# Performance work log

Measured on AMD Instinct MI355X. Metric: run time of the kernel, lower is better.

The kernel has to match this reference:

```python
"""Hybrid bidirectional encoder trunk: 2 interleaved layers with sandwich RMSNorm.

Layer 0: differential attention (two ALiBi-biased softmax maps per head, difference weighted
by a learned lambda, per-head RMSNorm, scale 1 - lambda_init). Layer 1: bidirectional RetNet
retention in chunkwise-recurrent form (forward and backward scans with separate multi-scale
decays, summed), per-head GroupNorm and swish output gate. Each layer is followed by a dense
squared-ReLU MLP. Sandwich norm: x += RMSNorm_post(sublayer(RMSNorm_pre(x))).

Inputs : x_prompt (BATCH, SEQ, D_MODEL), x_sample (DEC_BATCH, DEC_SEQ, D_MODEL), weights.
Outputs: (y_prompt (BATCH, SEQ, D_MODEL), y_sample (DEC_BATCH, DEC_SEQ, D_MODEL)).
"""
import math
import jax, jax.numpy as jnp
from jax import lax
import numpy as np

D_MODEL = 1024
BATCH = 32
SEQ = 2048
DEPTH = 2
DEC_BATCH = 16
DEC_SEQ = 4096

N_MIXERS = 2
EPS = 1e-6
D_FF = 4 * D_MODEL
DA_HEADS = 8
DA_HEAD_DIM = D_MODEL // DA_HEADS // 2
DA_V_DIM = 2 * DA_HEAD_DIM
Q_BLOCK = 128
RET_HEADS = 4
RET_QK_DIM = D_MODEL // RET_HEADS
RET_V_DIM = 2 * D_MODEL // RET_HEADS
RET_CHUNK = 128


F32 = jnp.float32


def rms_norm(x, g):
    xf = x.astype(F32)
    y = xf * lax.rsqrt(jnp.mean(xf * xf, axis=-1, keepdims=True) + EPS)
    return (y * g.astype(F32)).astype(x.dtype)


def alibi_slopes(n):
    return jnp.asarray(np.array([2.0 ** (-8.0 * (h + 1) / n) for h in range(n)], dtype=np.float32))


def lambda_init_fn(layer_idx):
    return 0.8 - 0.6 * math.exp(-0.3 * layer_idx)


def diff_attention(x, w_in, w_out, lq1, lk1, lq2, lk2, g_sub, layer_idx):
    B, S, _ = x.shape
    H, d = DA_HEADS, DA_HEAD_DIM
    qkv = x @ w_in
    q, k, v = jnp.split(qkv, [H * 2 * d, 2 * H * 2 * d], axis=-1)
    q = q.reshape(B, S, H, 2, d) * (d ** -0.5)
    k = k.reshape(B, S, H, 2, d)
    v = v.reshape(B, S, H, DA_V_DIM)
    lam_init = lambda_init_fn(layer_idx)
    lam = (jnp.exp(jnp.sum(lq1.astype(F32) * lk1.astype(F32)))
           - jnp.exp(jnp.sum(lq2.astype(F32) * lk2.astype(F32))) + lam_init)
    slopes = alibi_slopes(H)
    kpos = jnp.arange(S, dtype=F32)
    nq = S // Q_BLOCK
    qb = q.reshape(B, nq, Q_BLOCK, H, 2, d).transpose(1, 0, 2, 3, 4, 5)

    def block(args):
        q_blk, bi = args
        qpos = (bi * Q_BLOCK + jnp.arange(Q_BLOCK)).astype(F32)
        bias = -slopes[:, None, None] * jnp.abs(qpos[:, None] - kpos[None, :])
        s = jnp.einsum('bqhcd,bkhcd->bhcqk', q_blk, k).astype(F32) + bias[None, :, None]
        p = jax.nn.softmax(s, axis=-1)
        w = p[:, :, 0] - lam * p[:, :, 1]
        return jnp.einsum('bhqk,bkhe->bqhe', w.astype(v.dtype), v)

    o = lax.map(block, (qb, jnp.arange(nq)))
    o = o.transpose(1, 0, 2, 3, 4).reshape(B, S, H, DA_V_DIM)
    o = rms_norm(o, g_sub) * (1.0 - lam_init)
    return o.reshape(B, S, H * DA_V_DIM) @ w_out


def retention_scan(q, k, v, log_gamma):
    """Chunkwise-recurrent forward retention. q,k (B,S,H,dk), v (B,S,H,dv) float32; log_gamma (H,)."""
    B, S, H, dk = q.shape
    dv = v.shape[-1]
    C = RET_CHUNK
    N = S // C
    q = q.reshape(B, N, C, H, dk)
    k = k.reshape(B, N, C, H, dk)
    v = v.reshape(B, N, C, H, dv)
    idx = jnp.arange(C, dtype=F32)
    diff = idx[:, None] - idx[None, :]
    dmask = jnp.where(diff[None] >= 0,
                      jnp.exp(jnp.maximum(diff, 0.0)[None] * log_gamma[:, None, None]), 0.0)
    inner = jnp.einsum('bnihd,bnjhd->bnhij', q, k) * dmask[None, None]
    y_inner = jnp.einsum('bnhij,bnjhe->bnihe', inner, v)
    q_dec = q * jnp.exp((idx[:, None] + 1.0) * log_gamma[None, :])[:, :, None]
    k_dec = k * jnp.exp((C - 1.0 - idx)[:, None] * log_gamma[None, :])[:, :, None]
    chunk_decay = jnp.exp(C * log_gamma)[None, :, None, None]

    def step(state, xs):
        qn, kn, vn = xs
        y = jnp.einsum('bihd,bhde->bihe', qn, state)
        state = state * chunk_decay + jnp.einsum('bjhd,bjhe->bhde', kn, vn)
        return state, y

    init = jnp.zeros((B, H, dk, dv), F32)
    _, y_cross = lax.scan(step, init, (q_dec.swapaxes(0, 1), k_dec.swapaxes(0, 1), v.swapaxes(0, 1)))
    y = y_inner + y_cross.swapaxes(0, 1)
    return y.reshape(B, S, H, dv)


def retention(x, w_in, w_out, decay_fwd, decay_bwd, gn_w, gn_b):
    B, S, _ = x.shape
    H, dk, dv = RET_HEADS, RET_QK_DIM, RET_V_DIM
    proj = x @ w_in
    q, k, v, g = jnp.split(proj, [H * dk, 2 * H * dk, 2 * H * dk + H * dv], axis=-1)
    q = q.reshape(B, S, H, dk).astype(F32) * (dk ** -0.5)
    k = k.reshape(B, S, H, dk).astype(F32)
    v = v.reshape(B, S, H, dv).astype(F32)
    lg_f = jnp.log1p(-jnp.exp(decay_fwd.astype(F32)))
    lg_b = jnp.log1p(-jnp.exp(decay_bwd.astype(F32)))
    y_f = retention_scan(q, k, v, lg_f)
    y_b = retention_scan(q[:, ::-1], k[:, ::-1], v[:, ::-1], lg_b)[:, ::-1]
    y = y_f + y_b
    mu = jnp.mean(y, axis=-1, keepdims=True)
    yc = y - mu
    y = yc * lax.rsqrt(jnp.mean(yc * yc, axis=-1, keepdims=True) + EPS)
    y = y.reshape(B, S, H * dv) * gn_w.astype(F32) + gn_b.astype(F32)
    out = jax.nn.silu(g.astype(F32)) * y
    return out.astype(x.dtype) @ w_out


def squared_relu_mlp(x, w1, w2):
    return jnp.square(jax.nn.relu(x @ w1)) @ w2


def encoder_layer(x, layer_idx, norms, mixer_params, ffn_params):
    g_pre_mix, g_post_mix, g_pre_ffn, g_post_ffn = norms
    h = rms_norm(x, g_pre_mix)
    if layer_idx % N_MIXERS == 0:
        m = diff_attention(h, *mixer_params, layer_idx=layer_idx)
    else:
        m = retention(h, *mixer_params)
    x = x + rms_norm(m, g_post_mix)
    f = squared_relu_mlp(rms_norm(x, g_pre_ffn), *ffn_params)
    return x + rms_norm(f, g_post_ffn)


def setup_inputs(seed: int = 0) -> dict:
    key = jax.random.key(seed)
    ks = iter(jax.random.split(key, 48))

    def nrm(shape, scale):
        return jax.random.normal(next(ks), shape, F32) * scale

    def gain(n):
        return 1.0 + nrm((n,), 0.02)

    H_da, H_r = DA_HEADS, RET_HEADS
    ret_in = 2 * H_r * RET_QK_DIM + 2 * H_r * RET_V_DIM
    base_decay = (-5.0 - jnp.arange(H_r, dtype=F32)) * math.log(2.0)
    d = {}
    d['x_prompt'] = nrm((BATCH, SEQ, D_MODEL), 1.0)
    d['x_sample'] = nrm((DEC_BATCH, DEC_SEQ, D_MODEL), 1.0)
    d['l0_norm_pre_mix'] = gain(D_MODEL)
    d['l0_norm_post_mix'] = gain(D_MODEL)
    d['l0_norm_pre_ffn'] = gain(D_MODEL)
    d['l0_norm_post_ffn'] = gain(D_MODEL)
    d['l0_da_w_in'] = nrm((D_MODEL, 3 * H_da * 2 * DA_HEAD_DIM), D_MODEL ** -0.5)
    d['l0_da_w_out'] = nrm((H_da * DA_V_DIM, D_MODEL), (H_da * DA_V_DIM) ** -0.5)
    d['l0_da_lambda_q1'] = nrm((DA_HEAD_DIM,), 0.1)
    d['l0_da_lambda_k1'] = nrm((DA_HEAD_DIM,), 0.1)
    d['l0_da_lambda_q2'] = nrm((DA_HEAD_DIM,), 0.1)
    d['l0_da_lambda_k2'] = nrm((DA_HEAD_DIM,), 0.1)
    d['l0_da_subln'] = gain(DA_V_DIM)
    d['l0_ffn_w1'] = nrm((D_MODEL, D_FF), D_MODEL ** -0.5)
    d['l0_ffn_w2'] = nrm((D_FF, D_MODEL), D_FF ** -0.5)
    d['l1_norm_pre_mix'] = gain(D_MODEL)
    d['l1_norm_post_mix'] = gain(D_MODEL)
    d['l1_norm_pre_ffn'] = gain(D_MODEL)
    d['l1_norm_post_ffn'] = gain(D_MODEL)
    d['l1_ret_w_in'] = nrm((D_MODEL, ret_in), D_MODEL ** -0.5)
    d['l1_ret_w_out'] = nrm((H_r * RET_V_DIM, D_MODEL), (H_r * RET_V_DIM) ** -0.5)
    d['l1_ret_decay_fwd'] = base_decay + nrm((H_r,), 0.05)
    d['l1_ret_decay_bwd'] = base_decay + nrm((H_r,), 0.05)
    d['l1_ret_gn_w'] = gain(H_r * RET_V_DIM)
    d['l1_ret_gn_b'] = nrm((H_r * RET_V_DIM,), 0.02)
    d['l1_ffn_w1'] = nrm((D_MODEL, D_FF), D_MODEL ** -0.5)
    d['l1_ffn_w2'] = nrm((D_FF, D_MODEL), D_FF ** -0.5)
    return d


def reference(x_prompt, x_sample,
              l0_norm_pre_mix, l0_norm_post_mix, l0_norm_pre_ffn, l0_norm_post_ffn,
              l0_da_w_in, l0_da_w_out, l0_da_lambda_q1, l0_da_lambda_k1,
              l0_da_lambda_q2, l0_da_lambda_k2, l0_da_subln, l0_ffn_w1, l0_ffn_w2,
              l1_norm_pre_mix, l1_norm_post_mix, l1_norm_pre_ffn, l1_norm_post_ffn,
              l1_ret_w_in, l1_ret_w_out, l1_ret_decay_fwd, l1_ret_decay_bwd,
              l1_ret_gn_w, l1_ret_gn_b, l1_ffn_w1, l1_ffn_w2):
    layers = [
        ((l0_norm_pre_mix, l0_norm_post_mix, l0_norm_pre_ffn, l0_norm_post_ffn),
         (l0_da_w_in, l0_da_w_out, l0_da_lambda_q1, l0_da_lambda_k1,
          l0_da_lambda_q2, l0_da_lambda_k2, l0_da_subln),
         (l0_ffn_w1, l0_ffn_w2)),
        ((l1_norm_pre_mix, l1_norm_post_mix, l1_norm_pre_ffn, l1_norm_post_ffn),
         (l1_ret_w_in, l1_ret_w_out, l1_ret_decay_fwd, l1_ret_decay_bwd,
          l1_ret_gn_w, l1_ret_gn_b),
         (l1_ffn_w1, l1_ffn_w2)),
    ]

    def trunk(x):
        for i in range(DEPTH):
            norms, mixer_params, ffn_params = layers[i]
            x = encoder_layer(x, i, norms, mixer_params, ffn_params)
        return x

    y_prompt = trunk(x_prompt)
    y_sample = trunk(x_sample)
    return (y_prompt, y_sample)
```

## Files before the change

kernel.hip:

```cpp
#include <hip/hip_runtime.h>
#include <hip/hip_cooperative_groups.h>
#include <cstdio>
namespace cg = cooperative_groups;

#define LAS __attribute__((address_space(3)))
#define DI __device__ __forceinline__
typedef unsigned short bf16_t;
typedef short bf16x8 __attribute__((ext_vector_type(8)));
typedef short s16x4 __attribute__((ext_vector_type(4)));
typedef float f32x4 __attribute__((ext_vector_type(4)));
typedef float f32x16 __attribute__((ext_vector_type(16)));
typedef unsigned u32x4 __attribute__((ext_vector_type(4)));
typedef unsigned u32x2 __attribute__((ext_vector_type(2)));

constexpr int TG = 32768;
constexpr int NGROUPS = 2;
constexpr int NPH = 18;
constexpr int LDS_BYTES = 153600;
constexpr float EPS = 1e-6f;
#ifndef PM
#define PM 63
#endif

constexpr size_t WT_IN0 = 0, WT_OUT0 = 6291456, WT_W10 = 8388608, WT_W20 = 16777216, WT_IN1 = 25165824, WT_OUT1 = 37748736,
                 WT_W11 = 41943040, WT_W21 = 50331648, HALF_BASE = 58720256, HALF_STRIDE = 469762048, BUF_A = 0, BUF_Y = 67108864, BUF_BIG = 201326592, WS_BAR = 998244352, WS_NORM = 998244352 + 256, WS_END = 998244352 + 256 + 16384;

struct Params {
    const float* in[27];
    float* out;
    unsigned char* ws;
    int ph_lo, ph_hi;
};

DI unsigned cvtpk(float lo, float hi) { unsigned r; asm volatile("v_cvt_pk_bf16_f32 %0, %1, %2" : "=v"(r) : "v"(lo), "v"(hi)); return r; }
DI float bf2f(unsigned short b) { return __uint_as_float(((unsigned)b) << 16); }
DI float bflo(unsigned w) { return __uint_as_float(w << 16); }
DI float bfhi(unsigned w) { return __uint_as_float(w & 0xffff0000u); }
DI float wave_sum(float v) {
#pragma unroll
    for (int o = 32; o; o >>= 1) v += __shfl_xor(v, o);
    return v;
}
DI int opaque_tid() { int t = threadIdx.x; asm volatile("" : "+v"(t)); return t; }
DI int crow(int r, int hi) { return (r & 3) + 8 * (r >> 2) + 4 * hi; }

namespace pg8 {
constexpr int BM = 256, BK = 64, HALF = 128, HTB = HALF * BK * 2, STAGE_BYTES = 8 * HTB, NXCD = 8, WGM = 8;
DI int lds_byte(int r, int c) { const int st = (r >> 4) * 2 + (c >> 5), rr = r & 15, cc = c & 31, ob = rr * 64 + cc * 2; return st * 1024 + (ob ^ (((ob >> 9) & 1) << 5)); }
DI void stage_rc(int b, int& R, int& C) { const int st = b / 1024, sb = b % 1024, swz = sb ^ (((sb >> 9) & 1) << 5); R = (st >> 1) * 16 + swz / 64; C = (st & 1) * 32 + (swz % 64) / 2; }
DI int perm32(int rho) { const int n = rho >> 4, i = rho & 15; return 8 * (i >> 2) + 4 * n + (i & 3); }
struct Unit { int pm, pn; };
struct Gemm { const bf16_t* A; const bf16_t* Bt; int M, N, K; };
struct StaticOrder {
    int nM, nN, nwg, G, c;
    DI void init(int M, int N, int G_, int c_) { nM = M / BM; nN = N / BM; nwg = nM * nN; G = G_; c = c_; }
    DI bool next(int i, Unit& u) const {
        const long L = (long)i * G + c; if (L >= nwg) return false;
        int wgid = (int)L; { const int q = nwg / NXCD, r = nwg % NXCD, xcd = wgid % NXCD, off = wgid / NXCD; wgid = (xcd < r ? xcd * (q + 1) : r * (q + 1) + (xcd - r) * q) + off; }
        const int nig = WGM * nN, gid = wgid / nig, fm = gid * WGM, gsz = (nM - fm) < WGM ? (nM - fm) : WGM;
        u.pm = fm + ((wgid % nig) % gsz); u.pn = (wgid % nig) / gsz; return true;
    }
};
struct EpiBf16R {
    static constexpr bool PERM = true;
    bf16_t* O; int ldc; int act;
    DI void operator()(const f32x4 (&acc)[2][2][4][2], const Unit& u, int wr, int wc, int fr, int fq) const {
        const int row0 = u.pm * BM + wr * 64 + fr; const int col0 = u.pn * BM + wc * 32 + 8 * fq;
#pragma unroll
        for (int ai = 0; ai < 2; ++ai)
#pragma unroll
            for (int m = 0; m < 4; ++m) { bf16_t* rowp = O + (size_t)(row0 + ai * HALF + m * 16) * ldc + col0;
#pragma unroll
                for (int bj = 0; bj < 2; ++bj) { f32x4 v0 = acc[ai][bj][m][0], v1 = acc[ai][bj][m][1];
                    if (act) {
#pragma unroll
                        for (int j = 0; j < 4; ++j) { float a = fmaxf(v0[j], 0.f), b = fmaxf(v1[j], 0.f); v0[j] = a * a; v1[j] = b * b; } }
                    u32x4 w; w.x = cvtpk(v0[0], v0[1]); w.y = cvtpk(v0[2], v0[3]); w.z = cvtpk(v1[0], v1[1]); w.w = cvtpk(v1[2], v1[3]);
                    *(u32x4*)(rowp + bj * HALF) = w; } }
    }
};

template <class Epi, class Sched>
DI void gemm_phase(LAS unsigned char* lds, const Gemm g, const Sched& S, const Epi& E) {
    const int tid = opaque_tid(), wid = __builtin_amdgcn_readfirstlane(tid >> 6), lane = tid & 63, wr = wid >> 2, wc = wid & 3, fr = lane & 15, fq = lane >> 4;
    const int K = g.K, nt = K / BK;
    unsigned voffA[2], voffB[2];
#pragma unroll
    for (int i = 0; i < 2; ++i) { int R, C; stage_rc(tid * 16 + i * 8192, R, C); const int Rb = Epi::PERM ? ((R & ~31) + perm32(R & 31)) : R;
        voffA[i] = (unsigned)(R * K + C) * 2u; voffB[i] = (unsigned)(Rb * K + C) * 2u; }
    const size_t kstep = (size_t)(BK * 2);
    const size_t hstep = (size_t)HALF * K * 2;
    const size_t tstep = 2 * hstep;
    const unsigned ldsw = (unsigned)wid * 1024u;
    const int aoff = lds_byte(wr * 64 + fr, fq * 8), boff = lds_byte(wc * 32 + fr, fq * 8);
#define PG8_SA(b, h) (((b) * 2 + (h)) * HTB)
#define PG8_SB(b, h) ((4 + (b) * 2 + (h)) * HTB)
#define PG8_STAGE(bufoff, gbase, voff) do { _Pragma("unroll") for (int _i = 0; _i < 2; ++_i) \
        __builtin_amdgcn_global_load_lds((const unsigned*)((const char*)(gbase) + (voff)[_i]), (LAS unsigned*)(lds + (bufoff) + ldsw + _i * 8192), 16, 0, 0); } while (0)
#define PG8_LDA(dst, b, h) do { _Pragma("unroll") for (int m = 0; m < 4; ++m) _Pragma("unroll") for (int k = 0; k < 2; ++k) dst[m][k] = *(const LAS bf16x8*)(lds + PG8_SA(b, h) + aoff + m * 2048 + k * 1024); } while (0)
#define PG8_LDB(dst, b, h) do { _Pragma("unroll") for (int n = 0; n < 2; ++n) _Pragma("unroll") for (int k = 0; k < 2; ++k) dst[n][k] = *(const LAS bf16x8*)(lds + PG8_SB(b, h) + boff + n * 2048 + k * 1024); } while (0)
#define PG8_MMA(ai, bj, At, Bt) do { __builtin_amdgcn_s_setprio(1); _Pragma("unroll") for (int m = 0; m < 4; ++m) _Pragma("unroll") for (int n = 0; n < 2; ++n) _Pragma("unroll") for (int k = 0; k < 2; ++k) \
        acc[ai][bj][m][n] = __builtin_amdgcn_mfma_f32_16x16x32_bf16(Bt[n][k], At[m][k], acc[ai][bj][m][n], 0, 0, 0); __builtin_amdgcn_s_setprio(0); } while (0)
#define PG8_WAIT_V(n) asm volatile("s_waitcnt vmcnt(" #n ")" ::: "memory")
#define PG8_WAIT_L(n) asm volatile("s_waitcnt lgkmcnt(" #n ")" ::: "memory")
#define PG8_BAR __builtin_amdgcn_s_barrier()
#define PG8_SCHED __builtin_amdgcn_sched_barrier(0)
    Unit cur, nxt; int ui = 0;
    if (!S.next(0, cur)) return;
// ... 5 lines not shown
#pragma unroll
            for (int m = 0; m < 4; ++m)
#pragma unroll
                for (int n = 0; n < 2; ++n) acc[a][b][m][n] = (f32x4){0.f, 0.f, 0.f, 0.f};
    bf16x8 At[4][2], B0[2][2], B1[2][2];
    const char* cA = (const char*)g.A + (size_t)cur.pm * tstep; const char* cB = (const char*)g.Bt + (size_t)cur.pn * tstep;
    PG8_STAGE(PG8_SB(0, 0), cB, voffB); PG8_STAGE(PG8_SA(0, 0), cA, voffA); PG8_STAGE(PG8_SB(0, 1), cB + hstep, voffB); PG8_STAGE(PG8_SA(0, 1), cA + hstep, voffA);
    if (wr == 1) PG8_BAR;
    PG8_WAIT_V(4); PG8_BAR;
    PG8_STAGE(PG8_SB(1, 0), cB + kstep, voffB); PG8_STAGE(PG8_SA(1, 0), cA + kstep, voffA); PG8_STAGE(PG8_SB(1, 1), cB + hstep + kstep, voffB);
    PG8_WAIT_V(6); PG8_BAR;
    for (;;) {
        const bool has_next = S.next(ui + 1, nxt);
        const char* nA = has_next ? (const char*)g.A + (size_t)nxt.pm * tstep : cA; const char* nB = has_next ? (const char*)g.Bt + (size_t)nxt.pn * tstep : cB;
        for (int t = 0; t < nt; t += 2) {
            const bool last = (t == nt - 2);
            const char* a1 = cA + (size_t)(t + 1) * kstep;
            const char* a2 = last ? nA : cA + (size_t)(t + 2) * kstep; const char* b2 = last ? nB : cB + (size_t)(t + 2) * kstep;
            const char* a3 = a2 + kstep; const char* b3 = b2 + kstep;
            PG8_LDB(B0, 0, 0); PG8_SCHED; PG8_LDA(At, 0, 0); PG8_STAGE(PG8_SA(1, 1), a1 + hstep, voffA);
            PG8_WAIT_L(8); PG8_BAR; PG8_WAIT_L(0); PG8_MMA(0, 0, At, B0); PG8_BAR; PG8_SCHED;
            PG8_LDB(B1, 0, 1); PG8_STAGE(PG8_SB(0, 0), b2, voffB);
            PG8_BAR; PG8_WAIT_L(0); PG8_MMA(0, 1, At, B1); PG8_BAR;
            PG8_LDA(At, 0, 1); PG8_STAGE(PG8_SA(0, 0), a2, voffA);
            PG8_BAR; PG8_WAIT_L(0); PG8_MMA(1, 0, At, B0); PG8_BAR; PG8_SCHED;
            PG8_STAGE(PG8_SB(0, 1), b2 + hstep, voffB);
            PG8_WAIT_V(6); PG8_BAR; PG8_MMA(1, 1, At, B1); PG8_BAR;
            PG8_LDB(B0, 1, 0); PG8_SCHED; PG8_LDA(At, 1, 0); PG8_STAGE(PG8_SA(0, 1), a2 + hstep, voffA);
            PG8_WAIT_L(8); PG8_BAR; PG8_WAIT_L(0); PG8_MMA(0, 0, At, B0); PG8_BAR; PG8_SCHED;
            PG8_LDB(B1, 1, 1); PG8_STAGE(PG8_SB(1, 0), b3, voffB);
            PG8_BAR; PG8_WAIT_L(0); PG8_MMA(0, 1, At, B1); PG8_BAR;
            PG8_LDA(At, 1, 1); PG8_STAGE(PG8_SA(1, 0), a3, voffA);
            PG8_BAR; PG8_WAIT_L(0); PG8_MMA(1, 0, At, B0); PG8_BAR; PG8_SCHED;
            PG8_STAGE(PG8_SB(1, 1), b3 + hstep, voffB);
            PG8_WAIT_V(6); PG8_BAR; PG8_MMA(1, 1, At, B1); PG8_BAR;
        }
        E(acc, cur, wr, wc, fr, fq);
        if (!has_next) break;
#pragma unroll
        for (int a = 0; a < 2; ++a)
#pragma unroll
            for (int b = 0; b < 2; ++b)
#pragma unroll
                for (int m = 0; m < 4; ++m)
#pragma unroll
                    for (int n = 0; n < 2; ++n) acc[a][b][m][n] = (f32x4){0.f, 0.f, 0.f, 0.f};
        cur = nxt; cA = nA; cB = nB; ++ui;
    }
    PG8_WAIT_V(0);
    if (wr == 0) PG8_BAR;
    PG8_BAR;
#undef PG8_SA
#undef PG8_SB
#undef PG8_STAGE
#undef PG8_LDA
#undef PG8_LDB
#undef PG8_MMA
#undef PG8_WAIT_V
#undef PG8_WAIT_L
#undef PG8_BAR
#undef PG8_SCHED
}
}

DI void wt_tiles(const float* __restrict__ W, bf16_t* __restrict__ Wt, int K, int N, LAS unsigned char* lds, int& tile_base) {
    LAS float* t = (LAS float*)lds;
    const int nk = K / 64, nn = N / 64, ntl = nk * nn, tid = opaque_tid();
    for (int tl = ((int)blockIdx.x - tile_base % (int)gridDim.x + (int)gridDim.x) % (int)gridDim.x; tl < ntl; tl += gridDim.x) {
        const int tk = tl / nn, tn = tl % nn;
        { const int kk = tid >> 3, c8 = (tid & 7) * 8; const float* src = W + (size_t)(tk * 64 + kk) * N + tn * 64 + c8;
          const f32x4 a = *(const f32x4*)src, b = *(const f32x4*)(src + 4);
          LAS float* d = t + kk * 65 + c8; d[0] = a[0]; d[1] = a[1]; d[2] = a[2]; d[3] = a[3]; d[4] = b[0]; d[5] = b[1]; d[6] = b[2]; d[7] = b[3]; }
        __syncthreads();
        { const int n = tid >> 3, k8 = (tid & 7) * 8; float v[8];
#pragma unroll
          for (int j = 0; j < 8; ++j) v[j] = t[(k8 + j) * 65 + n];
          u32x4 w; w.x = cvtpk(v[0], v[1]); w.y = cvtpk(v[2], v[3]); w.z = cvtpk(v[4], v[5]); w.w = cvtpk(v[6], v[7]);
          *(u32x4*)(Wt + (size_t)(tn * 64 + n) * K + tk * 64 + k8) = w; }
        __syncthreads();
    }
    tile_base += ntl;
}

DI void phase_row(const bf16_t* m, const float* xsrc, float* xdst, bf16_t* hn, const float* gpost, const float* gnext, int rows, int cb, int Gb) {
    const int tid_ = opaque_tid(); const int lane = tid_ & 63, wid = tid_ >> 6;
    const int nw = Gb * 8;
    for (int row0 = cb * 8 + wid; row0 < rows; row0 += 2 * nw) {
        const int rws[2] = {row0, row0 + nw < rows ? row0 + nw : row0};
        float x[2][16]; u32x4 mw[2][2];
#pragma unroll
        for (int q = 0; q < 2; ++q)
#pragma unroll
            for (int c = 0; c < 2; ++c) { const float* s = xsrc + (size_t)rws[q] * 1024 + c * 512 + lane * 8; const f32x4 a = *(const f32x4*)s, b = *(const f32x4*)(s + 4);
#pragma unroll
                for (int j = 0; j < 4; ++j) { x[q][c * 8 + j] = a[j]; x[q][c * 8 + 4 + j] = b[j]; } }
        if (m) {
#pragma unroll
            for (int q = 0; q < 2; ++q)
#pragma unroll
                for (int c = 0; c < 2; ++c) mw[q][c] = *(const u32x4*)(m + (size_t)rws[q] * 1024 + c * 512 + lane * 8);
            f32x4 ga[2], gb[2];
#pragma unroll
            for (int c = 0; c < 2; ++c) { const float* gp = gpost + c * 512 + lane * 8; ga[c] = *(const f32x4*)gp; gb[c] = *(const f32x4*)(gp + 4); }
#pragma unroll
            for (int q = 0; q < 2; ++q) {
                float mv[16]; float ss = 0.f;
#pragma unroll
                for (int c = 0; c < 2; ++c)
#pragma unroll
                    for (int j = 0; j < 4; ++j) { mv[c * 8 + 2 * j] = bflo(mw[q][c][j]); mv[c * 8 + 2 * j + 1] = bfhi(mw[q][c][j]); }
#pragma unroll
                for (int j = 0; j < 16; ++j) ss += mv[j] * mv[j];
                ss = wave_sum(ss);
                const float r = rsqrtf(ss * (1.f / 1024.f) + EPS);
#pragma unroll
                for (int c = 0; c < 2; ++c)
#pragma unroll
                    for (int j = 0; j < 4; ++j) { x[q][c * 8 + j] += mv[c * 8 + j] * r * ga[c][j]; x[q][c * 8 + 4 + j] += mv[c * 8 + 4 + j] * r * gb[c][j]; }
            }
        }
        if (xdst) {
#pragma unroll
            for (int q = 0; q < 2; ++q)
#pragma unroll
                for (int c = 0; c < 2; ++c) { float* d = xdst + (size_t)rws[q] * 1024 + c * 512 + lane * 8;
                    *(f32x4*)d = (f32x4){x[q][c * 8], x[q][c * 8 + 1], x[q][c * 8 + 2], x[q][c * 8 + 3]}; *(f32x4*)(d + 4) = (f32x4){x[q][c * 8 + 4], x[q][c * 8 + 5], x[q][c * 8 + 6], x[q][c * 8 + 7]}; }
        }
        if (hn) {
            f32x4 ga[2], gb[2];
#pragma unroll
            for (int c = 0; c < 2; ++c) { const float* gp = gnext + c * 512 + lane * 8; ga[c] = *(const f32x4*)gp; gb[c] = *(const f32x4*)(gp + 4); }
#pragma unroll
            for (int q = 0; q < 2; ++q) {
                float ss = 0.f;
#pragma unroll
                for (int j = 0; j < 16; ++j) ss += x[q][j] * x[q][j];
                ss = wave_sum(ss);
                const float r = rsqrtf(ss * (1.f / 1024.f) + EPS);
#pragma unroll
                for (int c = 0; c < 2; ++c) {
                    u32x4 w; w.x = cvtpk(x[q][c * 8] * r * ga[c][0], x[q][c * 8 + 1] * r * ga[c][1]); w.y = cvtpk(x[q][c * 8 + 2] * r * ga[c][2], x[q][c * 8 + 3] * r * ga[c][3]);
                    w.z = cvtpk(x[q][c * 8 + 4] * r * gb[c][0], x[q][c * 8 + 5] * r * gb[c][1]); w.w = cvtpk(x[q][c * 8 + 6] * r * gb[c][2], x[q][c * 8 + 7] * r * gb[c][3]);
                    *(u32x4*)(hn + (size_t)rws[q] * 1024 + c * 512 + lane * 8) = w; }
            }
        }
    }
}

DI void phase_gn(bf16_t* y, const bf16_t* big, const float* gw, const float* gb, int rows, int cb, int Gb) {
    const int tid_ = opaque_tid(); const int lane = tid_ & 63, wid = tid_ >> 6;
    for (int row = cb * 8 + wid; row < rows; row += Gb * 8) {
        u32x4 yw[4], gq[4];
#pragma unroll
        for (int hh = 0; hh < 4; ++hh) { yw[hh] = *(const u32x4*)(y + (size_t)row * 2048 + hh * 512 + lane * 8); gq[hh] = *(const u32x4*)(big + (size_t)row * 2048 + hh * 512 + lane * 8); }
#pragma unroll
        for (int hh = 0; hh < 4; ++hh) {
            bf16_t* yp = y + (size_t)row * 2048 + hh * 512 + lane * 8;
            float v[8], g[8];
#pragma unroll
            for (int j = 0; j < 4; ++j) { v[2 * j] = bflo(yw[hh][j]); v[2 * j + 1] = bfhi(yw[hh][j]); g[2 * j] = bflo(gq[hh][j]); g[2 * j + 1] = bfhi(gq[hh][j]); }
            float s = 0.f;
#pragma unroll
            for (int j = 0; j < 8; ++j) s += v[j];
            const float mu = wave_sum(s) * (1.f / 512.f);
            float q = 0.f;
#pragma unroll
            for (int j = 0; j < 8; ++j) { v[j] -= mu; q += v[j] * v[j]; }
            const float rs = rsqrtf(wave_sum(q) * (1.f / 512.f) + EPS);
            const float* wp = gw + hh * 512 + lane * 8; const float* bp = gb + hh * 512 + lane * 8;
            const f32x4 w0 = *(const f32x4*)wp, w1 = *(const f32x4*)(wp + 4), b0 = *(const f32x4*)bp, b1 = *(const f32x4*)(bp + 4);
            float o[8];
#pragma unroll
            for (int j = 0; j < 8; ++j) { const float wj = j < 4 ? w0[j & 3] : w1[j & 3], bj = j < 4 ? b0[j & 3] : b1[j & 3];
                const float sg = g[j] / (1.f + __expf(-g[j])); o[j] = sg * (v[j] * rs * wj + bj); }
            u32x4 ow; ow.x = cvtpk(o[0], o[1]); ow.y = cvtpk(o[2], o[3]); ow.z = cvtpk(o[4], o[5]); ow.w = cvtpk(o[6], o[7]);
            *(u32x4*)yp = ow;
        }
    }
}

DI void phase_norms(const bf16_t* __restrict__ qkv, unsigned* norms, int S, int cb, int Gb) {
    const int tid = opaque_tid(), lane = tid & 63, wid = tid >> 6;
    for (int chunk = cb * 8 + wid; chunk < TG / 32; chunk += Gb * 8) {
        const int t0 = chunk * 32, b = t0 / S;
        float q2 = 0.f, k2 = 0.f, nz = 0.f;
#pragma unroll 2
        for (int t = 0; t < 32; ++t) {
            const bf16_t* row = qkv + (size_t)(t0 + t) * 3072 + lane * 16;
            const u32x4 qa = *(const u32x4*)row, qb = *(const u32x4*)(row + 8), ka = *(const u32x4*)(row + 1024), kb = *(const u32x4*)(row + 1032);
            float sq = 0.f, sk = 0.f, sd = 0.f;
#pragma unroll
            for (int j = 0; j < 4; ++j) {
                { const float a = bflo(qa[j]), c = bfhi(qa[j]), d = bflo(ka[j]), e = bfhi(ka[j]); sq += a * a + c * c; sk += d * d + e * e; sd += a * d + c * e; }
                { const float a = bflo(qb[j]), c = bfhi(qb[j]), d = bflo(kb[j]), e = bfhi(kb[j]); sq += a * a + c * c; sk += d * d + e * e; sd += a * d + c * e; } }
            sq += __shfl_xor(sq, 1); sk += __shfl_xor(sk, 1); sd += __shfl_xor(sd, 1);
            sq += __shfl_xor(sq, 2); sk += __shfl_xor(sk, 2); sd += __shfl_xor(sd, 2);
            q2 = fmaxf(q2, sq); k2 = fmaxf(k2, sk); nz = fmaxf(nz, -sd * (0.125f * 1.4426950408889634f));
        }
        if ((lane & 3) == 0) { unsigned* n = norms + ((b * 8 + (lane >> 3)) * 2 + ((lane & 7) >> 2)) * 4;
            atomicMax(n, __float_as_uint(q2)); atomicMax(n + 1, __float_as_uint(k2)); atomicMax(n + 2, __float_as_uint(nz)); }
    }
}

namespace da {
constexpr int SHM_V = 64 * 128 * 2, SHM_K = 64 * 128 * 2, LDQ = 3072, LDK = 3072;
constexpr float C = 0.125f * 1.4426950408889634f;
constexpr float THRZ = 8.f * 1.4426950408889634f;
#define KSWZ(row, colB) ((row) * 256 + ((colB) ^ (((row) & 7) << 4)))
#define SBAR() __builtin_amdgcn_sched_barrier(0)

DI void partialSM(f32x16& p0, f32x16& p1, float& m_reg, float& mn, float& alpha, float tb, float nsl) {
#pragma unroll
    for (int r = 0; r < 16; ++r) { const float t0 = tb + (float)((r & 3) + 8 * (r >> 2)); const float t1 = t0 + 32.f;
        p0[r] = fmaf(p0[r], C, nsl * fabsf(t0)); p1[r] = fmaf(p1[r], C, nsl * fabsf(t1)); }
    float pmax = p0[0];
#pragma unroll
    for (int r = 1; r < 16; ++r) pmax = fmaxf(pmax, p0[r]);
#pragma unroll
    for (int r = 0; r < 16; ++r) pmax = fmaxf(pmax, p1[r]);
    { auto rr = __builtin_amdgcn_permlane32_swap(__float_as_uint(pmax), __float_as_uint(pmax), false, false);
      pmax = fmaxf(__uint_as_float(rr[0]), __uint_as_float(rr[1])); }
    if (__builtin_expect(__all(pmax - m_reg <= THRZ), 1)) { mn = m_reg; alpha = 1.f; }
    else { mn = fmaxf(m_reg, pmax); alpha = __builtin_amdgcn_exp2f(m_reg - mn); m_reg = mn; }
#pragma unroll
    for (int r = 0; r < 16; ++r) { p0[r] -= mn; p1[r] -= mn; }
#pragma unroll
    for (int r = 0; r < 16; ++r) p0[r] = __builtin_amdgcn_exp2f(p0[r]);
}
DI void partialSM_lin(f32x16& p0, f32x16& p1, float& m_reg, float& mn, float& alpha, float tb, float sgn_nsl) {
    asm volatile("" : "+v"(sgn_nsl));
#pragma unroll
    for (int r = 0; r < 16; ++r) { const float k = sgn_nsl * (float)((r & 3) + 8 * (r >> 2)); p0[r] = fmaf(p0[r], C, k); p1[r] = fmaf(p1[r], C, k); }
    float mx0 = p0[0], mx1 = p1[0];
#pragma unroll
    for (int r = 1; r < 16; ++r) { mx0 = fmaxf(mx0, p0[r]); mx1 = fmaxf(mx1, p1[r]); }
    const float base0 = sgn_nsl * tb, base1 = base0 + 32.f * sgn_nsl;
    float pmax = fmaxf(mx0 + base0, mx1 + base1);
    { auto rr = __builtin_amdgcn_permlane32_swap(__float_as_uint(pmax), __float_as_uint(pmax), false, false);
      pmax = fmaxf(__uint_as_float(rr[0]), __uint_as_float(rr[1])); }
    if (__builtin_expect(__all(pmax - m_reg <= THRZ), 1)) { mn = m_reg; alpha = 1.f; }
    else { mn = fmaxf(m_reg, pmax); alpha = __builtin_amdgcn_exp2f(m_reg - mn); m_reg = mn; }
    const float d0 = mn - base0, d1 = mn - base1;
#pragma unroll
    for (int r = 0; r < 16; ++r) { p0[r] -= d0; p1[r] -= d1; }
#pragma unroll
    for (int r = 0; r < 16; ++r) p0[r] = __builtin_amdgcn_exp2f(p0[r]);
}
DI void finishSM(f32x16& p0, f32x16& p1, float alpha, float& l_reg, bf16x8& pa0, bf16x8& pa1, bf16x8& pa2, bf16x8& pa3) {
#pragma unroll
    for (int r = 0; r < 16; ++r) p1[r] = __builtin_amdgcn_exp2f(p1[r]);
    float ps = 0;
#pragma unroll
    for (int r = 0; r < 16; ++r) ps += p0[r];
#pragma unroll
    for (int r = 0; r < 16; ++r) ps += p1[r];
    { auto rr = __builtin_amdgcn_permlane32_swap(__float_as_uint(ps), __float_as_uint(ps), false, false);
      ps = __uint_as_float(rr[0]) + __uint_as_float(rr[1]); }
    l_reg = l_reg * alpha + ps;
#define PK4(P, BASE, OUT) do { unsigned a0 = cvtpk(P[BASE + 0], P[BASE + 1]), a1 = cvtpk(P[BASE + 2], P[BASE + 3]);   \
    unsigned b0 = cvtpk(P[BASE + 4], P[BASE + 5]), b1 = cvtpk(P[BASE + 6], P[BASE + 7]);                              \
    auto r0 = __builtin_amdgcn_permlane32_swap(a0, b0, false, false); auto r1 = __builtin_amdgcn_permlane32_swap(a1, b1, false, false); \
    u32x4 w = {r0[0], r1[0], r0[1], r1[1]}; OUT = __builtin_bit_cast(bf16x8, w); } while (0)
    PK4(p0, 0, pa0); PK4(p0, 8, pa1); PK4(p1, 0, pa2); PK4(p1, 8, pa3);
#undef PK4
}
DI void qkt(f32x16& p0, f32x16& p1, const LAS unsigned char* Ks, const bf16x8* qr, int r32, int hi, int cmap) {
// ... 182 lines not shown
#pragma unroll
            for (int jj = 0; jj < 4; ++jj) { const int i = i0 + 4 * quad + jj; const float qd = 0.0625f * __builtin_amdgcn_exp2f(lg * (float)(dir ? 128 - i : i + 1));
#pragma unroll
                for (int nb = 0; nb < 4; ++nb) yc[nb][jj] *= qd; }
#pragma unroll
            for (int i = 0; i < 8; ++i) *(LAS bf16x8*)(lds + KIMG + ((tid >> 5) + 16 * i) * KP + (tid & 31) * 16) = kr[i];
#pragma unroll
            for (int i = 0; i < 2; ++i) { const int row = (tid >> 3) + 64 * i; const u32x4 w = vr[i];
                const float kd = __builtin_amdgcn_exp2f(lg * (float)(dir ? row : 127 - row));
                u32x4 o; o.x = cvtpk(bflo(w.x) * kd, bfhi(w.x) * kd); o.y = cvtpk(bflo(w.y) * kd, bfhi(w.y) * kd);
                o.z = cvtpk(bflo(w.z) * kd, bfhi(w.z) * kd); o.w = cvtpk(bflo(w.w) * kd, bfhi(w.w) * kd);
                *(LAS u32x4*)(lds + VIMG + row * VP + (tid & 7) * 16) = o; }
            LBAR();
            if (dir == 1) {
                float yf[16];
#pragma unroll
                for (int nb = 0; nb < 4; ++nb)
#pragma unroll
                    for (int jj = 0; jj < 4; ++jj) yf[nb * 4 + jj] = bf2f(Yl[(tok0 + i0 + 4 * quad + jj) * 2048 + 16 * nb]);
                const int i = i0 + l15;
#pragma unroll 1
                for (int t = 0; t < 4; ++t) {
                    f32x4 sc0 = (f32x4){0.f, 0.f, 0.f, 0.f}, sc1 = (f32x4){0.f, 0.f, 0.f, 0.f};
#pragma unroll
                    for (int s = 0; s < 8; ++s) {
                        const bf16x8 A0 = *(const LAS bf16x8*)(lds + KIMG + (32 * t + l15) * KP + (32 * s + 8 * quad) * 2);
                        const bf16x8 A1 = *(const LAS bf16x8*)(lds + KIMG + (32 * t + 16 + l15) * KP + (32 * s + 8 * quad) * 2);
                        sc0 = __builtin_amdgcn_mfma_f32_16x16x32_bf16(A0, qf[s], sc0, 0, 0, 0);
                        sc1 = __builtin_amdgcn_mfma_f32_16x16x32_bf16(A1, qf[s], sc1, 0, 0, 0);
                        if ((s & 3) == 3) __builtin_amdgcn_sched_barrier(0); }
#pragma unroll
                    for (int jj = 0; jj < 4; ++jj) {
                        { const int j = 32 * t + 4 * quad + jj; const float a = (i > j) ? ((float)(i - j) * lgf - (float)j * lgb) : (-(float)i * lgb);
                          float w = __builtin_amdgcn_exp2f(a) * 0.0625f; if (i == j) w *= 2.f; sc0[jj] *= w; }
                        { const int j = 32 * t + 16 + 4 * quad + jj; const float a = (i > j) ? ((float)(i - j) * lgf - (float)j * lgb) : (-(float)i * lgb);
                          float w = __builtin_amdgcn_exp2f(a) * 0.0625f; if (i == j) w *= 2.f; sc1[jj] *= w; } }
                    u32x4 pw; pw.x = cvtpk(sc0[0], sc0[1]); pw.y = cvtpk(sc0[2], sc0[3]); pw.z = cvtpk(sc1[0], sc1[1]); pw.w = cvtpk(sc1[2], sc1[3]);
#pragma unroll
                    for (int nb = 0; nb < 4; ++nb) {
                        LAS unsigned char* vb = lds + VIMG + (32 * t + 4 * quad + tq) * VP + (16 * nb) * 2 + 8 * tp;
                        const s16x4 lo = trr(vb), hi = trr(vb + 16 * VP);
                        yc[nb] = __builtin_amdgcn_mfma_f32_16x16x32_bf16(__builtin_bit_cast(bf16x8, pw), CAT8(lo, hi), yc[nb], 0, 0, 0); }
                }
#pragma unroll
                for (int nb = 0; nb < 4; ++nb)
#pragma unroll
                    for (int jj = 0; jj < 4; ++jj) yc[nb][jj] += yf[nb * 4 + jj];
            }
#pragma unroll
            for (int nb = 0; nb < 4; ++nb)
#pragma unroll
                for (int jj = 0; jj < 4; ++jj) Yl[(tok0 + i0 + 4 * quad + jj) * 2048 + 16 * nb] = (bf16_t)(cvtpk(yc[nb][jj], 0.f) & 0xffffu);
            if (nn + 1 < N) RLOAD(dir ? n - 1 : n + 1);
#pragma unroll
            for (int i = 0; i < 16; ++i) { st0[i] *= cd; st1[i] *= cd; }
#pragma unroll 2
            for (int s = 0; s < 8; ++s) {
                LAS unsigned char* ka = lds + KIMG + (16 * s + 8 * h2 + tq) * KP + (db * 32 + 16 * gsub) * 2 + 8 * tp;
                LAS unsigned char* va = lds + VIMG + (16 * s + 8 * h2 + tq) * VP + (16 * gsub) * 2 + 8 * tp;
                const s16x4 alo = trr(ka), ahi = trr(ka + 4 * KP);
                const s16x4 b0lo = trr(va), b0hi = trr(va + 4 * VP), b1lo = trr(va + 64), b1hi = trr(va + 4 * VP + 64);
                const bf16x8 A = CAT8(alo, ahi);
                st0 = __builtin_amdgcn_mfma_f32_32x32x16_bf16(A, CAT8(b0lo, b0hi), st0, 0, 0, 0);
                st1 = __builtin_amdgcn_mfma_f32_32x32x16_bf16(A, CAT8(b1lo, b1hi), st1, 0, 0, 0); }
#pragma unroll
            for (int g = 0; g < 4; ++g) {
                u32x2 w0, w1; w0.x = cvtpk(st0[4 * g], st0[4 * g + 1]); w0.y = cvtpk(st0[4 * g + 2], st0[4 * g + 3]); w1.x = cvtpk(st1[4 * g], st1[4 * g + 1]); w1.y = cvtpk(st1[4 * g + 2], st1[4 * g + 3]);
                *(LAS u32x2*)(lds + snxt + r * SP + (db * 32 + 8 * g + 4 * h2) * 2) = w0;
                *(LAS u32x2*)(lds + snxt + (32 + r) * SP + (db * 32 + 8 * g + 4 * h2) * 2) = w1; }
            LBAR();
        }
#undef RLOAD
    }
    __syncthreads();
}
}

DI void grid_barrier(unsigned* ctr, unsigned target) {
    __syncthreads();
    if (threadIdx.x == 0) {
        __builtin_amdgcn_fence(__ATOMIC_RELEASE, "agent");
        asm volatile("s_waitcnt vmcnt(0)" ::: "memory");
        __hip_atomic_fetch_add(ctr, 1u, __ATOMIC_RELAXED, __HIP_MEMORY_SCOPE_AGENT);
        while (__hip_atomic_load(ctr, __ATOMIC_RELAXED, __HIP_MEMORY_SCOPE_AGENT) < target) __builtin_amdgcn_s_sleep(2);
        __builtin_amdgcn_fence(__ATOMIC_ACQUIRE, "agent");
        asm volatile("s_waitcnt vmcnt(0)" ::: "memory");
    }
    __syncthreads();
}

__global__ __launch_bounds__(512, 2) void mega(Params p) {
    extern __shared__ __attribute__((aligned(16))) unsigned char shm[];
    LAS unsigned char* lds = (LAS unsigned char*)shm;
    cg::grid_group grid = cg::this_grid();
    unsigned* barctr = (unsigned*)(p.ws + WS_BAR); unsigned nbar = 0;
    const int G = gridDim.x, bid = blockIdx.x;
    const int half = (bid >> 3) & 1, c = ((bid >> 4) << 3) | (bid & 7), Gh = G >> 1;
    const int vid = (c & 7) * (Gh >> 3) + (c >> 3);
    unsigned char* ws = p.ws;
    unsigned char* hb = ws + HALF_BASE + (size_t)half * HALF_STRIDE;
    bf16_t* bufA = (bf16_t*)(hb + BUF_A); bf16_t* bufY = (bf16_t*)(hb + BUF_Y); bf16_t* bufBig = (bf16_t*)(hb + BUF_BIG);
    unsigned* normw = (unsigned*)(ws + WS_NORM) + half * 2048;
    const int nph = NGROUPS * NPH;
    if (p.ph_lo < 0) grid.sync();
    for (int ph = p.ph_lo; ph < p.ph_hi && ph < nph; ++ph) {
        if (ph == 0) {
          if (PM & 1) {
            int tb = 0;
            wt_tiles(p.in[6], (bf16_t*)(ws + WT_IN0), 1024, 3072, lds, tb);
            wt_tiles(p.in[7], (bf16_t*)(ws + WT_OUT0), 1024, 1024, lds, tb);
            wt_tiles(p.in[13], (bf16_t*)(ws + WT_W10), 1024, 4096, lds, tb);
            wt_tiles(p.in[14], (bf16_t*)(ws + WT_W20), 4096, 1024, lds, tb);
            wt_tiles(p.in[19], (bf16_t*)(ws + WT_IN1), 1024, 6144, lds, tb);
            wt_tiles(p.in[20], (bf16_t*)(ws + WT_OUT1), 2048, 1024, lds, tb);
            wt_tiles(p.in[25], (bf16_t*)(ws + WT_W11), 1024, 4096, lds, tb);
            wt_tiles(p.in[26], (bf16_t*)(ws + WT_W21), 4096, 1024, lds, tb);
          }
        }
        {
            const int g = ph / NPH, s = ph % NPH;
            const int smp = half == 0 ? g : 1 - g;
            const float* xin = (smp ? p.in[1] : p.in[0]) + (size_t)half * TG * 1024;
            float* xout = p.out + (size_t)(smp ? 65536 : 0) * 1024 + (size_t)half * TG * 1024;
            const int S = smp ? 4096 : 2048, BG = TG / S;
            int gk = -1; const bf16_t* gA = nullptr; const bf16_t* gB = nullptr; bf16_t* gO = nullptr; int gN = 0, gK = 0, gact = 0;
            switch (s) {
                case 0: if (c == 0) { for (int i = threadIdx.x; i < 2048; i += 512) normw[i] = 0u; }
                        if (PM & 2) phase_row(nullptr, xin, nullptr, bufA, nullptr, p.in[2], TG, c, Gh); break;
                case 1: gk = 1; gA = bufA; gB = (const bf16_t*)(ws + WT_IN0); gO = bufBig; gN = 3072; gK = 1024; break;
                case 2: phase_norms(bufBig, normw, S, c, Gh); break;
                case 3: if (PM & 8) {
                    const int ln_ = threadIdx.x & 63;
                    const float s1 = wave_sum(p.in[8][ln_] * p.in[9][ln_]), s2 = wave_sum(p.in[10][ln_] * p.in[11][ln_]);
                    const float lam = expf(s1) - expf(s2) + 0.2f;
                    const int nQB = S / 128, nit = BG * 8 * nQB, NT = S / 64;
                    unsigned* qctr = barctr + 16 + half * 2 + g;
                    const unsigned* norms = normw;
                    LAS unsigned* itw = (LAS unsigned*)(lds + 67584);
                    for (;;) {
                        if (threadIdx.x == 0) *itw = __hip_atomic_fetch_add(qctr, 1u, __ATOMIC_RELAXED, __HIP_MEMORY_SCOPE_AGENT);
                        __syncthreads();
                        const int it = (int)*itw;
                        __syncthreads();
                        if (it >= nit) break;
                        const int hh = 7 - it / (BG * nQB), rem = it % (BG * nQB), b = rem / nQB, qb = rem % nQB;
                        const float msl = exp2f(-(float)(hh + 1)) * 1.4426950408889634f;
                        float W = 0.f;
#pragma unroll
                        for (int c = 0; c < 2; ++c) { const unsigned* n = norms + ((b * 8 + hh) * 2 + c) * 4;
                            const float q2 = __uint_as_float(__hip_atomic_load(n, __ATOMIC_RELAXED, __HIP_MEMORY_SCOPE_AGENT)), k2 = __uint_as_float(__hip_atomic_load(n + 1, __ATOMIC_RELAXED, __HIP_MEMORY_SCOPE_AGENT)),
                                        nz = __uint_as_float(__hip_atomic_load(n + 2, __ATOMIC_RELAXED, __HIP_MEMORY_SCOPE_AGENT));
                            W = fmaxf(W, (0.125f * 1.4426950408889634f * sqrtf(q2 * k2) * 1.001f + nz + 30.f) / msl); }
                        const int q0 = qb * 128;
                        const float lo_key = (float)q0 - W - 63.f, hi_key = (float)(q0 + 127) + W;
                        int tlo = lo_key <= 0.f ? 0 : (int)ceilf(lo_key * (1.f / 64.f)); int thi = hi_key >= (float)(S - 1) ? NT - 1 : (int)floorf(hi_key * (1.f / 64.f));
                        if (tlo > 2 * qb) tlo = 2 * qb; if (thi < 2 * qb + 1) thi = 2 * qb + 1;
                        if (((thi - tlo + 1) & 1) != 0) { if (thi < NT - 1) ++thi; else --tlo; }
                        const bf16_t* base = bufBig + (size_t)b * S * 3072;
                        da::attn_item(base + (size_t)q0 * 3072 + hh * 128, base + 1024 + hh * 128, base + 2048 + hh * 128,
                                      bufA + ((size_t)b * S + q0) * 1024 + hh * 128, q0, tlo, thi - tlo + 1, -msl, lam, p.in[12], lds);
                    }
                } break;
                case 4: gk = 1; gA = bufA; gB = (const bf16_t*)(ws + WT_OUT0); gO = bufY; gN = 1024; gK = 1024; break;
                case 5: if (PM & 2) phase_row(bufY, xin, xout, bufA, p.in[3], p.in[4], TG, c, Gh); break;
                case 6: gk = 1; gA = bufA; gB = (const bf16_t*)(ws + WT_W10); gO = bufBig; gN = 4096; gK = 1024; gact = 1; break;
                case 7: gk = 1; gA = bufBig; gB = (const bf16_t*)(ws + WT_W20); gO = bufA; gN = 1024; gK = 4096; break;
                case 8: if (PM & 2) phase_row(bufA, xout, xout, bufA, p.in[5], p.in[15], TG, c, Gh); break;
                case 9: gk = 1; gA = bufA; gB = (const bf16_t*)(ws + WT_IN1); gO = bufBig; gN = 4096; gK = 1024; break;
                case 10: if (PM & 16) {
                    const int nit = BG * 4 * 8;
                    for (int it = vid; it < nit; it += Gh) {
                        const int sl = it & 7, hh = (it >> 3) & 3, b = it >> 5;
                        const float lgf = log1pf(-expf(p.in[21][hh])) * 1.4426950408889634f, lgb = log1pf(-expf(p.in[22][hh])) * 1.4426950408889634f;
                        rt::ret_item(bufBig + (size_t)b * S * 4096, bufY + (size_t)b * S * 2048, S, hh, sl, lgf, lgb, lds);
                    }
                } break;
                case 11: gk = 1; gA = bufA; gB = (const bf16_t*)(ws + WT_IN1) + (size_t)4096 * 1024; gO = bufBig; gN = 2048; gK = 1024; break;
                case 12: if (PM & 32) phase_gn(bufY, bufBig, p.in[23], p.in[24], TG, c, Gh); break;
                case 13: gk = 1; gA = bufY; gB = (const bf16_t*)(ws + WT_OUT1); gO = bufA; gN = 1024; gK = 2048; break;
                case 14: if (PM & 2) phase_row(bufA, xout, xout, bufA, p.in[16], p.in[17], TG, c, Gh); break;
                case 15: gk = 1; gA = bufA; gB = (const bf16_t*)(ws + WT_W11); gO = bufBig; gN = 4096; gK = 1024; gact = 1; break;
                case 16: gk = 1; gA = bufBig; gB = (const bf16_t*)(ws + WT_W21); gO = bufA; gN = 1024; gK = 4096; break;
                case 17: if (PM & 2) phase_row(bufA, xout, xout, nullptr, p.in[18], nullptr, TG, c, Gh); break;
            }
            if ((PM & 4) && gk == 1) {
                pg8::Gemm gm; gm.A = gA; gm.Bt = gB; gm.M = TG; gm.N = gN; gm.K = gK;
                pg8::StaticOrder so; so.init(TG, gN, Gh, c);
                pg8::EpiBf16R ep; ep.O = gO; ep.ldc = gN; ep.act = gact;
                pg8::gemm_phase<pg8::EpiBf16R, pg8::StaticOrder>(lds, gm, so, ep);
            }
        }
        if (ph + 1 < p.ph_hi && ph + 1 < nph) {
            if (ph == 0) grid_barrier(barctr, (unsigned)G);
            else { ++nbar; grid_barrier(barctr + 32 + 16 * half, nbar * (unsigned)Gh); } }
    }
}

extern "C" void kernel_launch(void* const* d_in, const int* in_sizes, int n_in, void* d_out, int out_size, void* d_ws, size_t ws_size, hipStream_t stream) {
    static int grid_blocks = 0;
    if (grid_blocks == 0) {
        if (n_in != 27 || ws_size < WS_END) { fprintf(stderr, "kernel_launch: unexpected n_in %d / ws_size %zu (need %zu)\n", n_in, ws_size, (size_t)WS_END); grid_blocks = -1; return; }
        int dev = 0, cus = 0, per_cu = 0;
        hipGetDevice(&dev);
        hipDeviceGetAttribute(&cus, hipDeviceAttributeMultiprocessorCount, dev);
        if (hipFuncSetAttribute((const void*)mega, hipFuncAttributeMaxDynamicSharedMemorySize, LDS_BYTES) != hipSuccess) { fprintf(stderr, "kernel_launch: hipFuncSetAttribute failed\n"); grid_blocks = -1; return; }
        hipOccupancyMaxActiveBlocksPerMultiprocessor(&per_cu, (const void*)mega, 512, LDS_BYTES);
        if (per_cu < 1) { fprintf(stderr, "kernel_launch: occupancy query says %d blocks/CU\n", per_cu); per_cu = 1; }
        grid_blocks = cus * per_cu;
        grid_blocks &= ~15;
        fprintf(stderr, "kernel_launch: grid %d (cus %d x %d)\n", grid_blocks, cus, per_cu);
    }
    if (grid_blocks < 0) return;
    Params p{};
    for (int i = 0; i < 27; ++i) p.in[i] = (const float*)d_in[i];
    p.out = (float*)d_out; p.ws = (unsigned char*)d_ws; p.ph_lo = 0; p.ph_hi = 1 << 20;
    if (hipMemsetAsync((char*)d_ws + WS_BAR, 0, 256, stream) != hipSuccess) { fprintf(stderr, "kernel_launch: memset failed\n"); return; }
    void* args[] = {&p};
    hipError_t e = hipLaunchCooperativeKernel((const void*)mega, dim3(grid_blocks), dim3(512), args, LDS_BYTES, stream);
    if (e != hipSuccess) fprintf(stderr, "cooperative launch failed: %s (grid %d)\n", hipGetErrorString(e), grid_blocks);
}
```

Baseline: 13.24 ms.

## Run both inputs sequentially on the whole grid instead of split half-grids

Removes the scheme where the grid was split into two halves, each processing half the tokens of the prompt and sample inputs in opposite order with its own barrier counters and scratch buffers. The full grid now processes all 65536 tokens of one input per phase group, with a single grid-wide barrier and one set of workspace buffers. The barrier spin-wait sleep is also lengthened to cut atomic polling traffic. In exchange, every barrier spans all blocks and waits longer to wake, and the two inputs can no longer overlap different phase types.

```diff
diff --git a/kernel.hip b/kernel.hip
--- a/kernel.hip
+++ b/kernel.hip
@@ -13,7 +13,7 @@
 typedef unsigned u32x4 __attribute__((ext_vector_type(4)));
 typedef unsigned u32x2 __attribute__((ext_vector_type(2)));
 
-constexpr int TG = 32768;
+constexpr int TG = 65536;
 constexpr int NGROUPS = 2;
 constexpr int NPH = 18;
 constexpr int LDS_BYTES = 153600;
@@ -23,7 +23,7 @@
 #endif
 
 constexpr size_t WT_IN0 = 0, WT_OUT0 = 6291456, WT_W10 = 8388608, WT_W20 = 16777216, WT_IN1 = 25165824, WT_OUT1 = 37748736,
-                 WT_W11 = 41943040, WT_W21 = 50331648, HALF_BASE = 58720256, HALF_STRIDE = 469762048, BUF_A = 0, BUF_Y = 67108864, BUF_BIG = 201326592, WS_BAR = 998244352, WS_NORM = 998244352 + 256, WS_END = 998244352 + 256 + 16384;
+                 WT_W11 = 41943040, WT_W21 = 50331648, BUF_A = 58720256, BUF_Y = 192937984, BUF_BIG = 461373440, WS_BAR = 998244352, WS_NORM = 998244352 + 256, WS_END = 998244352 + 256 + 8192;
 
 struct Params {
     const float* in[27];
@@ -195,10 +195,10 @@
     tile_base += ntl;
 }
 
-DI void phase_row(const bf16_t* m, const float* xsrc, float* xdst, bf16_t* hn, const float* gpost, const float* gnext, int rows, int cb, int Gb) {
+DI void phase_row(const bf16_t* m, const float* xsrc, float* xdst, bf16_t* hn, const float* gpost, const float* gnext, int rows) {
     const int tid_ = opaque_tid(); const int lane = tid_ & 63, wid = tid_ >> 6;
-    const int nw = Gb * 8;
-    for (int row0 = cb * 8 + wid; row0 < rows; row0 += 2 * nw) {
+    const int nw = gridDim.x * 8;
+    for (int row0 = blockIdx.x * 8 + wid; row0 < rows; row0 += 2 * nw) {
         const int rws[2] = {row0, row0 + nw < rows ? row0 + nw : row0};
         float x[2][16]; u32x4 mw[2][2];
 #pragma unroll
@@ -260,9 +260,9 @@
     }
 }
 
-DI void phase_gn(bf16_t* y, const bf16_t* big, const float* gw, const float* gb, int rows, int cb, int Gb) {
+DI void phase_gn(bf16_t* y, const bf16_t* big, const float* gw, const float* gb, int rows) {
     const int tid_ = opaque_tid(); const int lane = tid_ & 63, wid = tid_ >> 6;
-    for (int row = cb * 8 + wid; row < rows; row += Gb * 8) {
+    for (int row = blockIdx.x * 8 + wid; row < rows; row += gridDim.x * 8) {
         u32x4 yw[4], gq[4];
 #pragma unroll
         for (int hh = 0; hh < 4; ++hh) { yw[hh] = *(const u32x4*)(y + (size_t)row * 2048 + hh * 512 + lane * 8); gq[hh] = *(const u32x4*)(big + (size_t)row * 2048 + hh * 512 + lane * 8); }
@@ -292,9 +292,9 @@
     }
 }
 
-DI void phase_norms(const bf16_t* __restrict__ qkv, unsigned* norms, int S, int cb, int Gb) {
+DI void phase_norms(const bf16_t* __restrict__ qkv, unsigned* norms, int S) {
     const int tid = opaque_tid(), lane = tid & 63, wid = tid >> 6;
-    for (int chunk = cb * 8 + wid; chunk < TG / 32; chunk += Gb * 8) {
+    for (int chunk = blockIdx.x * 8 + wid; chunk < TG / 32; chunk += gridDim.x * 8) {
         const int t0 = chunk * 32, b = t0 / S;
         float q2 = 0.f, k2 = 0.f, nz = 0.f;
 #pragma unroll 2
@@ -643,7 +643,7 @@
         __builtin_amdgcn_fence(__ATOMIC_RELEASE, "agent");
         asm volatile("s_waitcnt vmcnt(0)" ::: "memory");
         __hip_atomic_fetch_add(ctr, 1u, __ATOMIC_RELAXED, __HIP_MEMORY_SCOPE_AGENT);
-        while (__hip_atomic_load(ctr, __ATOMIC_RELAXED, __HIP_MEMORY_SCOPE_AGENT) < target) __builtin_amdgcn_s_sleep(2);
+        while (__hip_atomic_load(ctr, __ATOMIC_RELAXED, __HIP_MEMORY_SCOPE_AGENT) < target) __builtin_amdgcn_s_sleep(100);
         __builtin_amdgcn_fence(__ATOMIC_ACQUIRE, "agent");
         asm volatile("s_waitcnt vmcnt(0)" ::: "memory");
     }
@@ -656,12 +656,9 @@
     cg::grid_group grid = cg::this_grid();
     unsigned* barctr = (unsigned*)(p.ws + WS_BAR); unsigned nbar = 0;
     const int G = gridDim.x, bid = blockIdx.x;
-    const int half = (bid >> 3) & 1, c = ((bid >> 4) << 3) | (bid & 7), Gh = G >> 1;
-    const int vid = (c & 7) * (Gh >> 3) + (c >> 3);
+    const int vid = (bid & 7) * (G >> 3) + (bid >> 3);
     unsigned char* ws = p.ws;
-    unsigned char* hb = ws + HALF_BASE + (size_t)half * HALF_STRIDE;
-    bf16_t* bufA = (bf16_t*)(hb + BUF_A); bf16_t* bufY = (bf16_t*)(hb + BUF_Y); bf16_t* bufBig = (bf16_t*)(hb + BUF_BIG);
-    unsigned* normw = (unsigned*)(ws + WS_NORM) + half * 2048;
+    bf16_t* bufA = (bf16_t*)(ws + BUF_A); bf16_t* bufY = (bf16_t*)(ws + BUF_Y); bf16_t* bufBig = (bf16_t*)(ws + BUF_BIG);
     const int nph = NGROUPS * NPH;
     if (p.ph_lo < 0) grid.sync();
     for (int ph = p.ph_lo; ph < p.ph_hi && ph < nph; ++ph) {
@@ -680,23 +677,22 @@
         }
         {
             const int g = ph / NPH, s = ph % NPH;
-            const int smp = half == 0 ? g : 1 - g;
-            const float* xin = (smp ? p.in[1] : p.in[0]) + (size_t)half * TG * 1024;
-            float* xout = p.out + (size_t)(smp ? 65536 : 0) * 1024 + (size_t)half * TG * 1024;
-            const int S = smp ? 4096 : 2048, BG = TG / S;
+            const float* xin = g == 0 ? p.in[0] : p.in[1];
+            float* xout = p.out + (size_t)g * TG * 1024;
+            const int S = g == 0 ? 2048 : 4096, BG = TG / S;
             int gk = -1; const bf16_t* gA = nullptr; const bf16_t* gB = nullptr; bf16_t* gO = nullptr; int gN = 0, gK = 0, gact = 0;
             switch (s) {
-                case 0: if (c == 0) { for (int i = threadIdx.x; i < 2048; i += 512) normw[i] = 0u; }
-                        if (PM & 2) phase_row(nullptr, xin, nullptr, bufA, nullptr, p.in[2], TG, c, Gh); break;
+                case 0: if (bid == 0) { for (int i = threadIdx.x; i < 2048; i += 512) ((unsigned*)(ws + WS_NORM))[i] = 0u; }
+                        if (PM & 2) phase_row(nullptr, xin, nullptr, bufA, nullptr, p.in[2], TG); break;
                 case 1: gk = 1; gA = bufA; gB = (const bf16_t*)(ws + WT_IN0); gO = bufBig; gN = 3072; gK = 1024; break;
-                case 2: phase_norms(bufBig, normw, S, c, Gh); break;
+                case 2: phase_norms(bufBig, (unsigned*)(ws + WS_NORM), S); break;
                 case 3: if (PM & 8) {
                     const int ln_ = threadIdx.x & 63;
                     const float s1 = wave_sum(p.in[8][ln_] * p.in[9][ln_]), s2 = wave_sum(p.in[10][ln_] * p.in[11][ln_]);
                     const float lam = expf(s1) - expf(s2) + 0.2f;
                     const int nQB = S / 128, nit = BG * 8 * nQB, NT = S / 64;
-                    unsigned* qctr = barctr + 16 + half * 2 + g;
-                    const unsigned* norms = normw;
+                    unsigned* qctr = barctr + 16 + g;
+                    const unsigned* norms = (const unsigned*)(ws + WS_NORM);
                     LAS unsigned* itw = (LAS unsigned*)(lds + 67584);
                     for (;;) {
                         if (threadIdx.x == 0) *itw = __hip_atomic_fetch_add(qctr, 1u, __ATOMIC_RELAXED, __HIP_MEMORY_SCOPE_AGENT);
@@ -723,37 +719,35 @@
                     }
                 } break;
                 case 4: gk = 1; gA = bufA; gB = (const bf16_t*)(ws + WT_OUT0); gO = bufY; gN = 1024; gK = 1024; break;
-                case 5: if (PM & 2) phase_row(bufY, xin, xout, bufA, p.in[3], p.in[4], TG, c, Gh); break;
+                case 5: if (PM & 2) phase_row(bufY, xin, xout, bufA, p.in[3], p.in[4], TG); break;
                 case 6: gk = 1; gA = bufA; gB = (const bf16_t*)(ws + WT_W10); gO = bufBig; gN = 4096; gK = 1024; gact = 1; break;
                 case 7: gk = 1; gA = bufBig; gB = (const bf16_t*)(ws + WT_W20); gO = bufA; gN = 1024; gK = 4096; break;
-                case 8: if (PM & 2) phase_row(bufA, xout, xout, bufA, p.in[5], p.in[15], TG, c, Gh); break;
+                case 8: if (PM & 2) phase_row(bufA, xout, xout, bufA, p.in[5], p.in[15], TG); break;
                 case 9: gk = 1; gA = bufA; gB = (const bf16_t*)(ws + WT_IN1); gO = bufBig; gN = 4096; gK = 1024; break;
                 case 10: if (PM & 16) {
                     const int nit = BG * 4 * 8;
-                    for (int it = vid; it < nit; it += Gh) {
+                    for (int it = vid; it < nit; it += G) {
                         const int sl = it & 7, hh = (it >> 3) & 3, b = it >> 5;
                         const float lgf = log1pf(-expf(p.in[21][hh])) * 1.4426950408889634f, lgb = log1pf(-expf(p.in[22][hh])) * 1.4426950408889634f;
                         rt::ret_item(bufBig + (size_t)b * S * 4096, bufY + (size_t)b * S * 2048, S, hh, sl, lgf, lgb, lds);
                     }
                 } break;
                 case 11: gk = 1; gA = bufA; gB = (const bf16_t*)(ws + WT_IN1) + (size_t)4096 * 1024; gO = bufBig; gN = 2048; gK = 1024; break;
-                case 12: if (PM & 32) phase_gn(bufY, bufBig, p.in[23], p.in[24], TG, c, Gh); break;
+                case 12: if (PM & 32) phase_gn(bufY, bufBig, p.in[23], p.in[24], TG); break;
                 case 13: gk = 1; gA = bufY; gB = (const bf16_t*)(ws + WT_OUT1); gO = bufA; gN = 1024; gK = 2048; break;
-                case 14: if (PM & 2) phase_row(bufA, xout, xout, bufA, p.in[16], p.in[17], TG, c, Gh); break;
+                case 14: if (PM & 2) phase_row(bufA, xout, xout, bufA, p.in[16], p.in[17], TG); break;
                 case 15: gk = 1; gA = bufA; gB = (const bf16_t*)(ws + WT_W11); gO = bufBig; gN = 4096; gK = 1024; gact = 1; break;
                 case 16: gk = 1; gA = bufBig; gB = (const bf16_t*)(ws + WT_W21); gO = bufA; gN = 1024; gK = 4096; break;
-                case 17: if (PM & 2) phase_row(bufA, xout, xout, nullptr, p.in[18], nullptr, TG, c, Gh); break;
+                case 17: if (PM & 2) phase_row(bufA, xout, xout, nullptr, p.in[18], nullptr, TG); break;
             }
             if ((PM & 4) && gk == 1) {
                 pg8::Gemm gm; gm.A = gA; gm.Bt = gB; gm.M = TG; gm.N = gN; gm.K = gK;
-                pg8::StaticOrder so; so.init(TG, gN, Gh, c);
+                pg8::StaticOrder so; so.init(TG, gN, G, bid);
                 pg8::EpiBf16R ep; ep.O = gO; ep.ldc = gN; ep.act = gact;
                 pg8::gemm_phase<pg8::EpiBf16R, pg8::StaticOrder>(lds, gm, so, ep);
             }
         }
-        if (ph + 1 < p.ph_hi && ph + 1 < nph) {
-            if (ph == 0) grid_barrier(barctr, (unsigned)G);
-            else { ++nbar; grid_barrier(barctr + 32 + 16 * half, nbar * (unsigned)Gh); } }
+        if (ph + 1 < p.ph_hi && ph + 1 < nph) { ++nbar; grid_barrier(barctr, nbar * (unsigned)G); }
     }
 }
 
@@ -768,7 +762,7 @@
         hipOccupancyMaxActiveBlocksPerMultiprocessor(&per_cu, (const void*)mega, 512, LDS_BYTES);
         if (per_cu < 1) { fprintf(stderr, "kernel_launch: occupancy query says %d blocks/CU\n", per_cu); per_cu = 1; }
         grid_blocks = cus * per_cu;
-        grid_blocks &= ~15;
+        grid_blocks &= ~7;
         fprintf(stderr, "kernel_launch: grid %d (cus %d x %d)\n", grid_blocks, cus, per_cu);
     }
     if (grid_blocks < 0) return;
```

Result: no change. 13.05 ms (-1.5%).
